# Optimization experiments

Measured on AMD Instinct MI355X. Metric: run time of the kernel, lower is better.

The kernel has to match this reference:

```python
import math
import jax, jax.numpy as jnp
from jax import lax

D_MODEL = 1024
BATCH = 16
SEQ = 2048
DEPTH = 4

GRID_W = 64
CTX_LEN = 256
HEAD_DIM = 64
ROPE_BASE = 10000.0
EPS = 1e-6
Q_BLOCK = 128
N_MOD = 6
D_FF = 4 * D_MODEL
N_EVEN = (DEPTH + 1) // 2
N_ODD = DEPTH // 2

GQA_Q_HEADS = 12
GQA_KV_HEADS = 4
GQA_GROUP = GQA_Q_HEADS // GQA_KV_HEADS
GQA_Q_W = GQA_Q_HEADS * HEAD_DIM
GQA_KV_W = GQA_KV_HEADS * HEAD_DIM
SSM_WIDTH = 256
SSM_GROUP = 16
SSM_GROUPS = SSM_WIDTH // SSM_GROUP
SSM_STATE = 64
SSM_DT_MIN = 0.001
SSM_DT_MAX = 0.1
EVEN_IN_W = GQA_Q_W + 2 * GQA_KV_W + SSM_WIDTH
EVEN_MIX_W = GQA_Q_W + SSM_WIDTH

MLA_HEADS = 8
MLA_Q_RANK = 512
MLA_KV_RANK = 256
MLA_NOPE = 64
MLA_ROPE = 32
MLA_QK = MLA_NOPE + MLA_ROPE
MLA_V = 64
NA_HEADS = 8
NA_W = NA_HEADS * HEAD_DIM
NA_WIN_R = 8
NA_WIN_C = 16
ODD_IN_W = MLA_Q_RANK + MLA_KV_RANK + MLA_ROPE + 3 * NA_W
ODD_MIX_W = MLA_HEADS * MLA_V + NA_W


def rms_norm(x, g):
    xf = x.astype(jnp.float32)
    y = xf * lax.rsqrt(jnp.mean(jnp.square(xf), axis=-1, keepdims=True) + EPS)
    return (y * g.astype(jnp.float32)).astype(x.dtype)


def modulate(x, g, shift, scale):
    return rms_norm(x, g) * (1 + scale) + shift


def axial_rope_tables(n_tokens, rot_dim):
    t = jnp.arange(n_tokens)
    rows = (t // GRID_W).astype(jnp.float32)
    cols = (t % GRID_W).astype(jnp.float32)
    axis_dim = rot_dim // 2
    freqs = ROPE_BASE ** (-jnp.arange(0, axis_dim, 2, dtype=jnp.float32) / axis_dim)
    ang_r = rows[:, None] * freqs
    ang_c = cols[:, None] * freqs
    ang = jnp.concatenate([ang_r, ang_r, ang_c, ang_c], axis=-1)
    return jnp.cos(ang), jnp.sin(ang)


def apply_axial_rope(x, cos, sin):
    xf = x.astype(jnp.float32)
    x1, x2, x3, x4 = jnp.split(xf, 4, axis=-1)
    rot = jnp.concatenate([-x2, x1, -x4, x3], axis=-1)
    return (xf * cos[:, None, :] + rot * sin[:, None, :]).astype(x.dtype)


def blocked_attention(q, k, v, scale):
    b, n = q.shape[:2]
    nb = n // Q_BLOCK
    qb = jnp.swapaxes(q.reshape((b, nb, Q_BLOCK) + q.shape[2:]), 0, 1)

    def one_block(qblk):
        s = jnp.einsum('bqkgd,bskd->bkgqs', qblk, k, preferred_element_type=jnp.float32) * scale
        p = jax.nn.softmax(s, axis=-1).astype(v.dtype)
        return jnp.einsum('bkgqs,bskd->bqkgd', p, v)

    out = lax.map(one_block, qb)
    return jnp.swapaxes(out, 0, 1).reshape((b, n) + out.shape[3:])


def s5_discretize(lam_re, lam_im, log_dt, b_re, b_im):
    f32 = jnp.float32
    lam_re, lam_im = lam_re.astype(f32), lam_im.astype(f32)
    dt = jnp.exp(log_dt.astype(f32))[:, None]
    mag = jnp.exp(lam_re * dt)
    a_re = mag * jnp.cos(lam_im * dt)
    a_im = mag * jnp.sin(lam_im * dt)
    den = jnp.square(lam_re) + jnp.square(lam_im)
    f_re = ((a_re - 1.0) * lam_re + a_im * lam_im) / den
    f_im = (a_im * lam_re - (a_re - 1.0) * lam_im) / den
    b_re, b_im = b_re.astype(f32), b_im.astype(f32)
    bb_re = f_re[..., None] * b_re - f_im[..., None] * b_im
    bb_im = f_re[..., None] * b_im + f_im[..., None] * b_re
    return a_re, a_im, bb_re, bb_im


def _complex_affine_combine(e1, e2):
    a1r, a1i, b1r, b1i = e1
    a2r, a2i, b2r, b2i = e2
    return (a2r * a1r - a2i * a1i, a2r * a1i + a2i * a1r,
            a2r * b1r - a2i * b1i + b2r, a2r * b1i + a2i * b1r + b2i)


def s5_scan(u, a_re, a_im, bb_re, bb_im, h0=None):
    n = u.shape[1]
    bu_re = jnp.einsum('bngp,gsp->bngs', u, bb_re)
    bu_im = jnp.einsum('bngp,gsp->bngs', u, bb_im)
    shape = (1, n) + a_re.shape
    ar = jnp.broadcast_to(a_re, shape)
    ai = jnp.broadcast_to(a_im, shape)
    p_re, p_im, h_re, h_im = lax.associative_scan(_complex_affine_combine, (ar, ai, bu_re, bu_im), axis=1)
    if h0 is not None:
        h0_re, h0_im = h0[0][:, None], h0[1][:, None]
        h_re = h_re + p_re * h0_re - p_im * h0_im
        h_im = h_im + p_re * h0_im + p_im * h0_re
    return h_re, h_im


def s5_readout(h_re, h_im, c_re, c_im):
    return jnp.einsum('bngs,gps->bngp', h_re, c_re) - jnp.einsum('bngs,gps->bngp', h_im, c_im)


def maybe_flip(t, d):
    return t[:, ::-1] if d == 1 else t


def s5_mixer(u_lat, u_ctx, lam_re, lam_im, log_dt, b_re, b_im, c_re, c_im, d_skip, w_glu, b_glu, need_ctx):
    f32 = jnp.float32
    out_dtype = u_lat.dtype

    def grouped(u):
        return u.astype(f32).reshape(u.shape[:2] + (SSM_GROUPS, SSM_GROUP))

    ul, uc = grouped(u_lat), grouped(u_ctx)
    d_g = d_skip.astype(f32).reshape(SSM_GROUPS, SSM_GROUP)
    y_lat = d_g * ul
    y_ctx = d_g * uc if need_ctx else None
    for d in range(2):
        a_re, a_im, bb_re, bb_im = s5_discretize(lam_re[d], lam_im[d], log_dt[d], b_re[d], b_im[d])
        cr, ci = c_re[d].astype(f32), c_im[d].astype(f32)
        hc_re, hc_im = s5_scan(maybe_flip(uc, d), a_re, a_im, bb_re, bb_im)
        hl_re, hl_im = s5_scan(maybe_flip(ul, d), a_re, a_im, bb_re, bb_im, h0=(hc_re[:, -1], hc_im[:, -1]))
        y_lat = y_lat + maybe_flip(s5_readout(hl_re, hl_im, cr, ci), d)
        if need_ctx:
            y_ctx = y_ctx + maybe_flip(s5_readout(hc_re, hc_im, cr, ci), d)
    wg, bg = w_glu.astype(f32), b_glu.astype(f32)

    def glu(y):
        y = jax.nn.gelu(y.reshape(y.shape[:2] + (SSM_WIDTH,)))
        return (y * jax.nn.sigmoid(y @ wg + bg)).astype(out_dtype)

    return glu(y_lat), (glu(y_ctx) if need_ctx else None)


def even_mixer(h_lat, h_ctx, w_in, w_out, g_q, g_k, lam_re, lam_im, log_dt, b_re, b_im, c_re, c_im,
               d_skip, w_glu, b_glu, need_ctx):
    b, n, _ = h_lat.shape
    n_ctx = h_ctx.shape[1]
    cos, sin = axial_rope_tables(n, HEAD_DIM)
    cuts = [GQA_Q_W, GQA_Q_W + GQA_KV_W, GQA_Q_W + 2 * GQA_KV_W]

    def project(h):
        t = h.shape[:2]
        q, k, v, u = jnp.split(h @ w_in, cuts, axis=-1)
        q = rms_norm(q.reshape(t + (GQA_Q_HEADS, HEAD_DIM)), g_q)
        k = rms_norm(k.reshape(t + (GQA_KV_HEADS, HEAD_DIM)), g_k)
        v = v.reshape(t + (GQA_KV_HEADS, HEAD_DIM))
        return q, k, v, u

    def grouped_q(q):
        return q.reshape(q.shape[:2] + (GQA_KV_HEADS, GQA_GROUP, HEAD_DIM))

    q_l, k_l, v_l, u_l = project(h_lat)
    q_c, k_c, v_c, u_c = project(h_ctx)
    q_l = apply_axial_rope(q_l, cos, sin)
    k_l = apply_axial_rope(k_l, cos, sin)
    scale = HEAD_DIM ** -0.5
    att_l = blocked_attention(grouped_q(q_l), jnp.concatenate([k_c, k_l], axis=1),
                              jnp.concatenate([v_c, v_l], axis=1), scale).reshape(b, n, GQA_Q_W)
    ssm_l, ssm_c = s5_mixer(u_l, u_c, lam_re, lam_im, log_dt, b_re, b_im, c_re, c_im, d_skip, w_glu, b_glu, need_ctx)
    out_l = jnp.concatenate([att_l, ssm_l], axis=-1) @ w_out
    out_c = None
    if need_ctx:
        att_c = blocked_attention(grouped_q(q_c), k_c, v_c, scale).reshape(b, n_ctx, GQA_Q_W)
        out_c = jnp.concatenate([att_c, ssm_c], axis=-1) @ w_out
    return out_l, out_c


def neighbourhood_attention(q, k, v, k_ctx, v_ctx, rpb, rows):
    b, n, h, dh = q.shape
    wr = min(NA_WIN_R, rows)
    n_loc = wr * NA_WIN_C
    scale = dh ** -0.5
    kg = k.reshape(b, rows, GRID_W, h, dh)
    vg = v.reshape(b, rows, GRID_W, h, dh)
    qg = jnp.swapaxes(q.reshape(b, rows, GRID_W, h, dh), 0, 1)
    row_start = jnp.clip(jnp.arange(rows) - wr // 2, 0, rows - wr)
    q_col = jnp.arange(GRID_W)
    col_idx = jnp.clip(q_col - NA_WIN_C // 2, 0, GRID_W - NA_WIN_C)[:, None] + jnp.arange(NA_WIN_C)
    col_bias = rpb[:, :, col_idx - q_col[:, None] + (NA_WIN_C - 1)]

    def one_row(args):
        r, q_row = args
        rs = row_start[r]
        kw = lax.dynamic_slice_in_dim(kg, rs, wr, axis=1)[:, :, col_idx]
        vw = lax.dynamic_slice_in_dim(vg, rs, wr, axis=1)[:, :, col_idx]
        bias = jnp.transpose(col_bias[:, rs + jnp.arange(wr) - r + (NA_WIN_R - 1)], (0, 2, 1, 3))
        s_loc = jnp.einsum('bqhd,bjqchd->bhqjc', q_row, kw, preferred_element_type=jnp.float32) * scale + bias
        s_ctx = jnp.einsum('bqhd,bshd->bhqs', q_row, k_ctx, preferred_element_type=jnp.float32) * scale
        s = jnp.concatenate([s_loc.reshape(b, h, GRID_W, n_loc), s_ctx], axis=-1)
        p = jax.nn.softmax(s, axis=-1).astype(v.dtype)
        p_loc = p[..., :n_loc].reshape(b, h, GRID_W, wr, NA_WIN_C)
        return (jnp.einsum('bhqjc,bjqchd->bqhd', p_loc, vw)
                + jnp.einsum('bhqs,bshd->bqhd', p[..., n_loc:], v_ctx))

    out = lax.map(one_row, (jnp.arange(rows), qg))
    return jnp.swapaxes(out, 0, 1).reshape(b, n, h * dh)


def odd_mixer(h_lat, h_ctx, w_in, w_out, g_cq, g_ckv, w_uq, w_ukv, g_mq, g_mk, g_nq, g_nk, rpb, need_ctx):
    b, n, _ = h_lat.shape
    n_ctx = h_ctx.shape[1]
    rows = n // GRID_W
    cos, sin = axial_rope_tables(n, MLA_ROPE)
    c1 = MLA_Q_RANK
    c2 = c1 + MLA_KV_RANK
    c3 = c2 + MLA_ROPE
    cuts = [c1, c2, c3, c3 + NA_W, c3 + 2 * NA_W]

    def project(h):
        t = h.shape[:2]
        cq, ckv, kr, nq, nk, nv = jnp.split(h @ w_in, cuts, axis=-1)
        q = (rms_norm(cq, g_cq) @ w_uq).reshape(t + (MLA_HEADS, MLA_QK))
        kv = (rms_norm(ckv, g_ckv) @ w_ukv).reshape(t + (MLA_HEADS, MLA_NOPE + MLA_V))
        k = jnp.concatenate([kv[..., :MLA_NOPE],
                             jnp.broadcast_to(kr[:, :, None, :], t + (MLA_HEADS, MLA_ROPE))], axis=-1)
        mla = (rms_norm(q, g_mq), rms_norm(k, g_mk), kv[..., MLA_NOPE:])
        na = (rms_norm(nq.reshape(t + (NA_HEADS, HEAD_DIM)), g_nq),
              rms_norm(nk.reshape(t + (NA_HEADS, HEAD_DIM)), g_nk),
              nv.reshape(t + (NA_HEADS, HEAD_DIM)))
        return mla, na

    def rope_tail(t):
# ... rest of the reference not shown
```

## Files before the change

### kernel.hip

```cpp
#include <hip/hip_runtime.h>
#include <hip/hip_cooperative_groups.h>
#include <cstdio>
namespace cg = cooperative_groups;

typedef unsigned short u16;
using bf16x8 = __attribute__((ext_vector_type(8))) short;
using f32x16 = __attribute__((ext_vector_type(16))) float;
using f32x4 = __attribute__((ext_vector_type(4))) float;
typedef __attribute__((ext_vector_type(2))) __bf16 bf2_t;
using u32x4 = __attribute__((ext_vector_type(4))) unsigned;
#define DI __device__ __forceinline__
#define MFMA32(a, b, c) __builtin_amdgcn_mfma_f32_32x32x16_bf16((a), (b), (c), 0, 0, 0)
#define MFMA16(a, b, c) __builtin_amdgcn_mfma_f32_16x16x32_bf16((a), (b), (c), 0, 0, 0)

#ifndef GPROBE
#define GPROBE -1
#endif
#ifndef DUP_MASK
#define DUP_MASK 0
#endif
#define DUPN(bit) (((DUP_MASK) >> (bit)) & 1 ? 2 : 1)
constexpr int NTHR = 256;
constexpr int NLAT = 32768, NTOK = 36864, SP = 2304;
constexpr float EPSF = 1e-6f;
// ... 543 lines not shown
          for (int i = 0; i < 8; ++i) {
            float cs = rt[2048 + ti * 8 + i], sn = rt[2560 + ti * 8 + i];
            float x1 = v[i], x2 = v[i + 8];
            v[i] = x1 * cs - x2 * sn;
            v[i + 8] = x2 * cs + x1 * sn;
          }
        }
        store16(dstb + (((size_t)b * 8 + ntile) * SP + pos) * 96 + 16 * sub, v);
      }
    }
    if (EPI == EPI_UKV) {
      const int cl = tid & 63, tg = tid >> 6;
      u16* drow = (u16*)(ws + O_MVT) + (((size_t)b * 8 + ntile) * 64 + cl) * SP + pos0;
      for (int tk = tg; tk < 16; tk += 4) {
        float y[8];
#pragma unroll
        for (int e = 0; e < 8; ++e) {
          const int R = m0 + tk * 8 + e;
          float2 ps = *(const float2*)(PS + (size_t)R * 8 + 4);
          float rstd = rsqrtf((ps.x + ps.y) * (1.f / 256.f) + EPSF);
          y[e] = Cs[(tk * 8 + e) * CP + 64 + cl] * rstd;
        }
        uint4 a; a.x = pack2(y[0], y[1]); a.y = pack2(y[2], y[3]); a.z = pack2(y[4], y[5]); a.w = pack2(y[6], y[7]);
        *(uint4*)(drow + tk * 8) = a;
      }
    }
  }
}

template <int EPI, int PROBE = 0>
DI void gemm_phase(const P& p, const u16* __restrict__ A, const u16* __restrict__ Bt, int K, int mt, int ntn, int band,
                           const EpiArgs& ea, char* smem) {
  const int tid = otid(), lane = tid & 63, w = tid >> 6, wm = w >> 1, wn = w & 1, r = lane & 31, h = lane >> 5;
  u16* As = (u16*)smem;
  u16* Bs = As + 2 * 9216;
  float* Cs = (float*)smem;
  const int total = mt * ntn;
  const int mper = mt >> 3;
  const int nk = K >> 6;
  const int lrow = tid >> 3, lkc = (tid & 7) * 8;
  for (int t = blockIdx.x; t < total; t += gridDim.x) {
    const int xcd = t & 7, L = t >> 3;
    const int bandsz = band * ntn;
    const int bi = L / bandsz, rr = L - bi * bandsz;
    const int full = (ntn >> 3) * (band * 8);
    int mi_, ni_;
    if (rr < full) { int ch = rr / (band * 8); int wv = rr - ch * (band * 8); mi_ = wv % band; ni_ = ch * 8 + wv / band; }
    else { int r2 = rr - full; mi_ = r2 % band; ni_ = (ntn >> 3) * 8 + r2 / band; }
    const int mtile = xcd * mper + bi * band + mi_;
    const int ntile = ni_;
    constexpr bool AFF = (EPI == EPI_EVEN_IN || EPI == EPI_ODD_IN || EPI == EPI_RELU2);
    float* rsb = (float*)(smem + 73728);
    if (AFF && tid < 128) {
      const float* ps = (const float*)(p.ws + OFF_PSN) + (size_t)(mtile * 128 + tid) * 8;
      float4 p0 = *(const float4*)ps, p1 = *(const float4*)(ps + 4);
      rsb[tid] = rsqrtf((p0.x + p0.y + p0.z + p0.w + p1.x + p1.y + p1.z + p1.w) * (1.f / 1024.f) + EPSF);
    }
    const u16* Ag = A + (size_t)(mtile * 128 + lrow) * K + lkc;
    const u16* Bg = Bt + (size_t)(ntile * 128 + lrow) * K + lkc;
    f32x16 acc[2][2];
#pragma unroll
    for (int a = 0; a < 2; ++a)
#pragma unroll
      for (int c = 0; c < 2; ++c)
#pragma unroll
        for (int i = 0; i < 16; ++i) acc[a][c][i] = 0.f;
    uint4 ra0_0, ra0_1, ra0_2, ra0_3, rb0_0, rb0_1, rb0_2, rb0_3, ra1_0, ra1_1, ra1_2, ra1_3, rb1_0, rb1_1, rb1_2, rb1_3;
#define G_LD1(S, i, kt_) ra##S##_##i = *(const uint4*)(Ag + (size_t)(32 * i) * K + (kt_) * 64); rb##S##_##i = *(const uint4*)(Bg + (size_t)(32 * i) * K + (kt_) * 64);
#define G_LOAD(S, kt_) { G_LD1(S, 0, kt_) G_LD1(S, 1, kt_) G_LD1(S, 2, kt_) G_LD1(S, 3, kt_) }
#define L_ST1(S, i, buf_) *(uint4*)(As + (buf_) * 9216 + (lrow + 32 * i) * 72 + lkc) = ra##S##_##i; *(uint4*)(Bs + (buf_) * 9216 + (lrow + 32 * i) * 72 + lkc) = rb##S##_##i;
#define L_STORE(S, buf_) { L_ST1(S, 0, buf_) L_ST1(S, 1, buf_) L_ST1(S, 2, buf_) L_ST1(S, 3, buf_) }
#define G_COMPUTE(buf_) { \
      const u16* as = As + (buf_) * 9216 + (wm * 64 + r) * 72 + h * 8; \
      const u16* bs = Bs + (buf_) * 9216 + (wn * 64 + r) * 72 + h * 8; \
      _Pragma("unroll") for (int kk = 0; kk < 4; ++kk) { \
        bf16x8 a0 = *(const bf16x8*)(as + kk * 16), a1 = *(const bf16x8*)(as + 32 * 72 + kk * 16); \
        bf16x8 b0 = *(const bf16x8*)(bs + kk * 16), b1 = *(const bf16x8*)(bs + 32 * 72 + kk * 16); \
        acc[0][0] = MFMA32(a0, b0, acc[0][0]); acc[0][1] = MFMA32(a0, b1, acc[0][1]); \
        acc[1][0] = MFMA32(a1, b0, acc[1][0]); acc[1][1] = MFMA32(a1, b1, acc[1][1]); } }
#define LDFRAG(P_, kk) P_##a0 = *(const bf16x8*)(as_ + (kk) * 16); P_##a1 = *(const bf16x8*)(as_ + 32 * 72 + (kk) * 16); \
                       P_##b0 = *(const bf16x8*)(bs_ + (kk) * 16); P_##b1 = *(const bf16x8*)(bs_ + 32 * 72 + (kk) * 16);
#define MFMA4(P_) acc[0][0] = MFMA32(P_##a0, P_##b0, acc[0][0]); acc[0][1] = MFMA32(P_##a0, P_##b1, acc[0][1]); \
                  acc[1][0] = MFMA32(P_##a1, P_##b0, acc[1][0]); acc[1][1] = MFMA32(P_##a1, P_##b1, acc[1][1]);
#define G_PIPE(buf_, SNEXT, nbuf_, dost_) { \
      const u16* as_ = As + (buf_) * 9216 + (wm * 64 + r) * 72 + h * 8; \
      const u16* bs_ = Bs + (buf_) * 9216 + (wn * 64 + r) * 72 + h * 8; \
      bf16x8 f_a0, f_a1, f_b0, f_b1, g_a0, g_a1, g_b0, g_b1; \
      LDFRAG(f_, 0) \
      LDFRAG(g_, 1) \
      __builtin_amdgcn_sched_barrier(0); \
      MFMA4(f_) if (dost_) { L_ST1(SNEXT, 0, nbuf_) } \
      __builtin_amdgcn_sched_barrier(0); \
      LDFRAG(f_, 2) \
      MFMA4(g_) if (dost_) { L_ST1(SNEXT, 1, nbuf_) } \
      __builtin_amdgcn_sched_barrier(0); \
      LDFRAG(g_, 3) \
      MFMA4(f_) if (dost_) { L_ST1(SNEXT, 2, nbuf_) } \
      __builtin_amdgcn_sched_barrier(0); \
      MFMA4(g_) if (dost_) { L_ST1(SNEXT, 3, nbuf_) } }
#define G_COMPUTE_NOLDS() { \
      _Pragma("unroll") for (int kk = 0; kk < 4; ++kk) { \
        acc[0][0] = MFMA32(pa0, pb0, acc[0][0]); acc[0][1] = MFMA32(pa0, pb1, acc[0][1]); \
        acc[1][0] = MFMA32(pa1, pb0, acc[1][0]); acc[1][1] = MFMA32(pa1, pb1, acc[1][1]); } }
    bf16x8 pa0 = *(const bf16x8*)(As + r * 72 + h * 8), pa1 = *(const bf16x8*)(As + (32 + r) * 72 + h * 8);
    bf16x8 pb0 = *(const bf16x8*)(Bs + r * 72 + h * 8), pb1 = *(const bf16x8*)(Bs + (32 + r) * 72 + h * 8);
    (void)pa0; (void)pa1; (void)pb0; (void)pb1;
    G_LOAD(0, 0);
    G_LOAD(1, 1);
    L_STORE(0, 0);
    __syncthreads();
    for (int kt = 0; kt < nk; kt += 2) {
      if (kt + 2 < nk) { G_LOAD(0, kt + 2); }
      { G_PIPE(0, 1, 1, true) }
      __syncthreads();
      if (kt + 3 < nk) { G_LOAD(1, kt + 3); }
      { const bool st_ = kt + 2 < nk; G_PIPE(1, 0, 0, st_) }
      __syncthreads();
    }
    if (AFF) {
      const int mrow_ = (mtile * 128 >= NLAT) ? 16 : ((mtile * 128) >> 11);
#pragma unroll
      for (int c = 0; c < 2; ++c) {
        const float swc = ea.sw[(size_t)mrow_ * ea.sw_stride + ntile * 128 + wn * 64 + c * 32 + r];
#pragma unroll
        for (int a = 0; a < 2; ++a)
#pragma unroll
          for (int i = 0; i < 16; ++i) {
            const int row = wm * 64 + a * 32 + (i & 3) + 8 * (i >> 2) + 4 * h;
            Cs[row * CP + wn * 64 + c * 32 + r] = acc[a][c][i] * rsb[row] + swc;
          }
      }
    } else {
#pragma unroll
      for (int a = 0; a < 2; ++a)
#pragma unroll
        for (int c = 0; c < 2; ++c)
#pragma unroll
          for (int i = 0; i < 16; ++i)
            Cs[(wm * 64 + a * 32 + (i & 3) + 8 * (i >> 2) + 4 * h) * CP + wn * 64 + c * 32 + r] = acc[a][c][i];
    }
    __syncthreads();
    epilogue<EPI>(p, ea, Cs, mtile, ntile);
    __syncthreads();
  }
}

template <int DQK, bool NA>
DI void attn_phase(const u16* __restrict__ Q, const u16* __restrict__ Kb, const u16* __restrict__ Vt, int HQ, int HK,
                           float scale, u16* __restrict__ mix, int coloff, bool do_ctx, const float* __restrict__ rpb, char* smem) {
  constexpr int KP = DQK + 8;
  constexpr int NKK = DQK / 16;
  constexpr int KCH = DQK / 32;
  const int tid = otid(), lane = tid & 63, w = tid >> 6, r = lane & 31, h = lane >> 5;
  u16* Ks = (u16*)smem;
  u16* Vs = (u16*)(smem + 13312);
  float* rpbs = (float*)(smem + 22528);
  const int grp_heads = HQ / HK;
  const int nqb = 16 + (do_ctx ? 2 : 0);
  const int upg = grp_heads * nqb;
  const int total = 16 * HK * upg;
  const float sl2 = scale * LOG2E;
  for (int u = blockIdx.x; u < total; u += gridDim.x) {
    const int xcd = u & 7, L = u >> 3;
    const int grp = (L / upg) * 8 + xcd, wi = L % upg;
    const int b = grp / HK, hk = grp % HK;
    const int hq = hk * grp_heads + wi / nqb, qb = wi % nqb;
    const bool lat = qb < 16;
    const int qpos0 = lat ? 256 + 128 * qb : 128 * (qb - 16);
    int ntiles = lat ? 36 : 4;
    int rs0 = 0, rw = 0, rsw = 0;
    if (NA && lat) {
      int r0 = 2 * qb;
      rs0 = min(max(r0 - 4, 0), 24);
      int rs1 = min(max(r0 + 1 - 4, 0), 24);
      ntiles = 4 + (rs1 + 8 - rs0);
      rw = r0 + (w >> 1);
      rsw = min(max(rw - 4, 0), 24);
    }
    const int qpos = qpos0 + w * 32 + r;
    bf16x8 qf[NKK];
    {
      const u16* qp = Q + (((size_t)b * HQ + hq) * SP + qpos) * DQK + 8 * h;
#pragma unroll
      for (int kk = 0; kk < NKK; ++kk) qf[kk] = *(const bf16x8*)(qp + 16 * kk);
    }
    f32x16 o0, o1;
#pragma unroll
    for (int i = 0; i < 16; ++i) { o0[i] = 0.f; o1[i] = 0.f; }
    float m = -1e30f, l = 0.f;
    const u16* kbase = Kb + ((size_t)b * HK + hk) * SP * DQK;
    const u16* vbase = Vt + ((size_t)b * HK + hk) * 64 * SP;
    uint4 rk0, rk1, rk2 = make_uint4(0, 0, 0, 0), rv0, rv1;
#define KPOS_OF(i) ((NA && lat && (i) >= 4) ? 256 + 64 * (rs0 + (i) - 4) : 64 * (i))
#define ATT_GLOAD(kp) do { \
      rk0 = *(const uint4*)(kbase + (size_t)(kp) * DQK + tid * 8); \
      rk1 = *(const uint4*)(kbase + (size_t)(kp) * DQK + (tid + 256) * 8); \
      if (KCH > 2) rk2 = *(const uint4*)(kbase + (size_t)(kp) * DQK + (tid + 512) * 8); \
      rv0 = *(const uint4*)(vbase + (size_t)(tid >> 3) * SP + (kp) + (tid & 7) * 8); \
      rv1 = *(const uint4*)(vbase + (size_t)((tid >> 3) + 32) * SP + (kp) + (tid & 7) * 8); } while (0)
    { const int kp0 = KPOS_OF(0); ATT_GLOAD(kp0); }
    for (int ti = 0; ti < ntiles; ++ti) {
      __syncthreads();
      { int c = tid; *(uint4*)(Ks + (c / (DQK / 8)) * KP + (c % (DQK / 8)) * 8) = rk0; }
      { int c = tid + 256; *(uint4*)(Ks + (c / (DQK / 8)) * KP + (c % (DQK / 8)) * 8) = rk1; }
      if (KCH > 2) { int c = tid + 512; *(uint4*)(Ks + (c / (DQK / 8)) * KP + (c % (DQK / 8)) * 8) = rk2; }
      *(uint4*)(Vs + (tid >> 3) * 72 + (tid & 7) * 8) = rv0;
      *(uint4*)(Vs + ((tid >> 3) + 32) * 72 + (tid & 7) * 8) = rv1;
      if (NA && ti == 0) { for (int q = tid; q < 465; q += NTHR) rpbs[q] = rpb[hq * 465 + q]; }
      __syncthreads();
      if (ti + 1 < ntiles) { const int kp1 = KPOS_OF(ti + 1); ATT_GLOAD(kp1); }
      bool active = true;
      int jrow = 0;
      if (NA && lat && ti >= 4) { jrow = rs0 + ti - 4; active = (jrow >= rsw) && (jrow < rsw + 8); }
      if (active) {
        f32x16 s0, s1;
#pragma unroll
        for (int i = 0; i < 16; ++i) { s0[i] = 0.f; s1[i] = 0.f; }
#pragma unroll
        for (int kk = 0; kk < NKK; ++kk) {
          bf16x8 k0 = *(const bf16x8*)(Ks + r * KP + 16 * kk + 8 * h);
          bf16x8 k1 = *(const bf16x8*)(Ks + (32 + r) * KP + 16 * kk + 8 * h);
          s0 = MFMA32(k0, qf[kk], s0);
          s1 = MFMA32(k1, qf[kk], s1);
        }
        if (NA && lat && ti >= 4) {
          const int qc = (w & 1) * 32 + r;
          const int cs = min(max(qc - 8, 0), 48);
          const float* brow = rpbs + (jrow - rw + 7) * 31 + (15 - qc);
#pragma unroll
          for (int i = 0; i < 16; ++i) {
            int kc0 = (i & 3) + 8 * (i >> 2) + 4 * h, kc1 = kc0 + 32;
            bool v0 = (kc0 >= cs) && (kc0 < cs + 16), v1 = (kc1 >= cs) && (kc1 < cs + 16);
            float b0 = v0 ? brow[kc0] : 0.f, b1 = v1 ? brow[kc1] : 0.f;
            s0[i] = v0 ? (s0[i] * sl2 + b0 * LOG2E) : -1e30f;
            s1[i] = v1 ? (s1[i] * sl2 + b1 * LOG2E) : -1e30f;
          }
        } else {
#pragma unroll
          for (int i = 0; i < 16; ++i) { s0[i] *= sl2; s1[i] *= sl2; }
        }
        float tm = s0[0];
#pragma unroll
        for (int i = 1; i < 16; ++i) tm = fmaxf(tm, s0[i]);
#pragma unroll
        for (int i = 0; i < 16; ++i) tm = fmaxf(tm, s1[i]);
        tm = fmaxf(tm, __shfl_xor(tm, 32));
        const float mn = fmaxf(m, tm);
        const float alpha = __builtin_amdgcn_exp2f(m - mn);
        m = mn;
        float ps = 0.f;
#pragma unroll
        for (int i = 0; i < 16; ++i) { s0[i] = __builtin_amdgcn_exp2f(s0[i] - mn); ps += s0[i]; s1[i] = __builtin_amdgcn_exp2f(s1[i] - mn); ps += s1[i]; }
        l = l * alpha + ps;
#pragma unroll
        for (int i = 0; i < 16; ++i) { o0[i] *= alpha; o1[i] *= alpha; }
#pragma unroll
        for (int kt = 0; kt < 2; ++kt) {
#pragma unroll
          for (int sp = 0; sp < 2; ++sp) {
            u32x4 pu;
            pu[0] = pack2(kt ? s1[8 * sp + 0] : s0[8 * sp + 0], kt ? s1[8 * sp + 1] : s0[8 * sp + 1]);
            pu[1] = pack2(kt ? s1[8 * sp + 2] : s0[8 * sp + 2], kt ? s1[8 * sp + 3] : s0[8 * sp + 3]);
            pu[2] = pack2(kt ? s1[8 * sp + 4] : s0[8 * sp + 4], kt ? s1[8 * sp + 5] : s0[8 * sp + 5]);
            pu[3] = pack2(kt ? s1[8 * sp + 6] : s0[8 * sp + 6], kt ? s1[8 * sp + 7] : s0[8 * sp + 7]);
            const bf16x8 pfv = __builtin_bit_cast(bf16x8, pu);
            const int ko = 32 * kt + 16 * sp + 4 * h;
            const uint2 a0 = *(const uint2*)(Vs + r * 72 + ko), a1 = *(const uint2*)(Vs + r * 72 + ko + 8);
            const uint2 c0 = *(const uint2*)(Vs + (32 + r) * 72 + ko), c1 = *(const uint2*)(Vs + (32 + r) * 72 + ko + 8);
            u32x4 vau, vbu;
            vau[0] = a0.x; vau[1] = a0.y; vau[2] = a1.x; vau[3] = a1.y;
            vbu[0] = c0.x; vbu[1] = c0.y; vbu[2] = c1.x; vbu[3] = c1.y;
            const bf16x8 vav = __builtin_bit_cast(bf16x8, vau), vbv = __builtin_bit_cast(bf16x8, vbu);
            o0 = MFMA32(vav, pfv, o0);
            o1 = MFMA32(vbv, pfv, o1);
          }
        }
      }
    }
    l += __shfl_xor(l, 32);
    const float inv = 1.f / l;
    const int R = tok_row(b, qpos);
    u16* op = mix + (size_t)R * 1024 + coloff + hq * 64 + 4 * h;
#pragma unroll
    for (int g4 = 0; g4 < 4; ++g4) {
      uint2 a, c;
      a.x = pack2(o0[4 * g4] * inv, o0[4 * g4 + 1] * inv); a.y = pack2(o0[4 * g4 + 2] * inv, o0[4 * g4 + 3] * inv);
      c.x = pack2(o1[4 * g4] * inv, o1[4 * g4 + 1] * inv); c.y = pack2(o1[4 * g4 + 2] * inv, o1[4 * g4 + 3] * inv);
      *(uint2*)(op + 8 * g4) = a;
      *(uint2*)(op + 32 + 8 * g4) = c;
    }
  }
  __syncthreads();
}

DI void s5_pass1(const P& p, int j, char* smem) {
  const int tid = otid(), lane = tid & 63, w = tid >> 6;
  const float* U = (const float*)(p.ws + E_U);
  float2* E = (float2*)(p.ws + E_E);
  const float2* SA = (const float2*)(p.ws + OFF_SA);
  const float* SBB = (const float*)(p.ws + OFF_SBB);
  float* us = (float*)smem + w * 1024;
  for (int item = blockIdx.x; item < 4608; item += gridDim.x) {
    const int unit = item * 4 + w;
    const int c = unit % 36; const int t1 = unit / 36; const int dir = t1 & 1; const int t2 = t1 >> 1; const int g = t2 & 15; const int b = t2 >> 4;
#pragma unroll
    for (int i = 0; i < 4; ++i) {
      int idx = lane + 64 * i; int step = idx >> 2, quad = idx & 3;
      int tau = 64 * c + step;
      int pos = dir ? (tau < 256 ? 255 - tau : 2559 - tau) : tau;
      int row = tok_row(b, pos);
      *(float4*)(us + step * 16 + quad * 4) = *(const float4*)(U + (size_t)row * 256 + 16 * g + 4 * quad);
    }
    const int tidx = ((j * 2 + dir) * 16 + g) * 64 + lane;
    const float2 a = SA[tidx];
    float bbr[16], bbi[16];
#pragma unroll
    for (int q = 0; q < 4; ++q) {
      float4 t = *(const float4*)(SBB + (size_t)tidx * 32 + 4 * q); bbr[4 * q] = t.x; bbr[4 * q + 1] = t.y; bbr[4 * q + 2] = t.z; bbr[4 * q + 3] = t.w;
      float4 t2_ = *(const float4*)(SBB + (size_t)tidx * 32 + 16 + 4 * q); bbi[4 * q] = t2_.x; bbi[4 * q + 1] = t2_.y; bbi[4 * q + 2] = t2_.z; bbi[4 * q + 3] = t2_.w;
    }
    __builtin_amdgcn_wave_barrier();
    float hr = 0.f, hi = 0.f;
#pragma unroll 4
    for (int step = 0; step < 64; ++step) {
      float bur = 0.f, bui = 0.f;
#pragma unroll
      for (int q = 0; q < 4; ++q) {
        float4 uv = *(const float4*)(us + step * 16 + 4 * q);
        bur += bbr[4 * q] * uv.x + bbr[4 * q + 1] * uv.y + bbr[4 * q + 2] * uv.z + bbr[4 * q + 3] * uv.w;
        bui += bbi[4 * q] * uv.x + bbi[4 * q + 1] * uv.y + bbi[4 * q + 2] * uv.z + bbi[4 * q + 3] * uv.w;
      }
      float nr = a.x * hr - a.y * hi + bur;
      float ni = a.x * hi + a.y * hr + bui;
      hr = nr; hi = ni;
    }
    E[((((size_t)b * 16 + g) * 2 + dir) * 36 + c) * 64 + lane] = make_float2(hr, hi);
    __syncthreads();
  }
}

DI void s5_pass2(const P& p, int j, char* smem) {
  const int tid = otid(), lane = tid & 63, w = tid >> 6;
  const float* U = (const float*)(p.ws + E_U);
  const float2* E = (const float2*)(p.ws + E_E);
  const float2* SA = (const float2*)(p.ws + OFF_SA);
  const float2* SAL = (const float2*)(p.ws + OFF_SAL);
  const float* SBB = (const float*)(p.ws + OFF_SBB);
  u16* YG = (u16*)(p.ws + E_YG);
  char* wb = smem + w * 12544;
  float* us = (float*)wb; u16* Hs = (u16*)(wb + 4096); float* ys = (float*)(wb + 4096 + 4352);
  const int pcol = lane & 15, fq = lane >> 4;
  for (int item = blockIdx.x; item < 4608; item += gridDim.x) {
    const int Pc = item % 36; const int t1 = item / 36; const int gp = t1 & 7; const int b = t1 >> 3;
    const int g = gp * 2 + (w >> 1), dir = w & 1;
#pragma unroll
    for (int i = 0; i < 4; ++i) {
      int idx = lane + 64 * i; int k = idx >> 2, quad = idx & 3;
      int lt = dir ? 63 - k : k;
      int row = tok_row(b, 64 * Pc + lt);
      *(float4*)(us + k * 16 + quad * 4) = *(const float4*)(U + (size_t)row * 256 + 16 * g + 4 * quad);
    }
    const int tidx = ((j * 2 + dir) * 16 + g) * 64 + lane;
    const float2 a = SA[tidx], aL = SAL[tidx];
    float bbr[16], bbi[16];
#pragma unroll
    for (int q = 0; q < 4; ++q) {
      float4 t = *(const float4*)(SBB + (size_t)tidx * 32 + 4 * q); bbr[4 * q] = t.x; bbr[4 * q + 1] = t.y; bbr[4 * q + 2] = t.z; bbr[4 * q + 3] = t.w;
      float4 t2_ = *(const float4*)(SBB + (size_t)tidx * 32 + 16 + 4 * q); bbi[4 * q] = t2_.x; bbi[4 * q + 1] = t2_.y; bbi[4 * q + 2] = t2_.z; bbi[4 * q + 3] = t2_.w;
    }
    const int c = dir ? (Pc < 4 ? 3 - Pc : 39 - Pc) : Pc;
    float hr = 0.f, hi = 0.f;
    {
      const float2* Eb = E + ((((size_t)b * 16 + g) * 2 + dir) * 36) * 64 + lane;
      for (int cc = 0; cc < c; ++cc) {
        float2 e = Eb[(size_t)cc * 64];
        float nr = aL.x * hr - aL.y * hi + e.x;
        float ni = aL.x * hi + aL.y * hr + e.y;
        hr = nr; hi = ni;
      }
    }
    bf16x8 cf[4];
    {
      const size_t cbase = ((size_t)((j * 2 + dir) * 16 + g) * 16 + pcol) * 64;
#pragma unroll
      for (int ks = 0; ks < 4; ++ks) {
        const float* src = (ks < 2 ? p.c_re : p.c_im) + cbase + 32 * (ks & 1) + 8 * fq;
        float4 t0 = *(const float4*)src, t1_ = *(const float4*)(src + 4);
        const float sg = ks < 2 ? 1.f : -1.f;
        u32x4 cu;
        cu[0] = pack2(sg * t0.x, sg * t0.y); cu[1] = pack2(sg * t0.z, sg * t0.w);
        cu[2] = pack2(sg * t1_.x, sg * t1_.y); cu[3] = pack2(sg * t1_.z, sg * t1_.w);
        cf[ks] = __builtin_bit_cast(bf16x8, cu);
      }
    }
    __builtin_amdgcn_wave_barrier();
#pragma unroll 1
    for (int sub = 0; sub < 4; ++sub) {
#pragma unroll 4
      for (int k16 = 0; k16 < 16; ++k16) {
        const int k = sub * 16 + k16;
        float bur = 0.f, bui = 0.f;
#pragma unroll
        for (int q = 0; q < 4; ++q) {
          float4 uv = *(const float4*)(us + k * 16 + 4 * q);
          bur += bbr[4 * q] * uv.x + bbr[4 * q + 1] * uv.y + bbr[4 * q + 2] * uv.z + bbr[4 * q + 3] * uv.w;
          bui += bbi[4 * q] * uv.x + bbi[4 * q + 1] * uv.y + bbi[4 * q + 2] * uv.z + bbi[4 * q + 3] * uv.w;
        }
        float nr = a.x * hr - a.y * hi + bur;
        float ni = a.x * hi + a.y * hr + bui;
        hr = nr; hi = ni;
        Hs[k16 * 136 + lane] = f2bf(hr);
        Hs[k16 * 136 + 64 + lane] = f2bf(hi);
      }
      __builtin_amdgcn_wave_barrier();
      f32x4 acc = {0.f, 0.f, 0.f, 0.f};
#pragma unroll
      for (int ks = 0; ks < 4; ++ks) {
        bf16x8 af = *(const bf16x8*)(Hs + pcol * 136 + 32 * ks + 8 * fq);
        acc = MFMA16(af, cf[ks], acc);
      }
#pragma unroll
      for (int jj = 0; jj < 4; ++jj) {
        int k = sub * 16 + 4 * fq + jj;
        int lt = dir ? 63 - k : k;
        ys[lt * 16 + pcol] = acc[jj];
      }
      __builtin_amdgcn_wave_barrier();
    }
    __syncthreads();
#pragma unroll
    for (int i = 0; i < 8; ++i) {
      int idx = tid + 256 * i; int gi = idx >> 10, lt = (idx >> 4) & 63, pp = idx & 15;
      const char* w0 = smem + (2 * gi) * 12544; const char* w1 = smem + (2 * gi + 1) * 12544;
      const int gg = gp * 2 + gi;
      float y = ((const float*)(w0 + 8448))[lt * 16 + pp] + ((const float*)(w1 + 8448))[lt * 16 + pp]
              + p.ssm_d[j * 256 + 16 * gg + pp] * ((const float*)w0)[lt * 16 + pp];
      float t = 0.7978845608028654f * (y + 0.044715f * y * y * y);
      float ge = 0.5f * y * (1.f + tanhf(t));
      int row = tok_row(b, 64 * Pc + lt);
      YG[(size_t)row * 256 + 16 * gg + pp] = f2bf(ge);
    }
    __syncthreads();
  }
}

__global__ void __launch_bounds__(NTHR, 2) fwd_megakernel(P p) {
  __shared__ __attribute__((aligned(16))) char smem[SMEM_BYTES];
  cg::grid_group grid = cg::this_grid();
  char* ws = p.ws;
  float* XC = (float*)(ws + OFF_XC);
  u16* ABUF = (u16*)(ws + OFF_ABUF);
  const float* modv = (const float*)(ws + OFF_MODV);

  __shared__ uint4 xb_words;
  unsigned* barw = (unsigned*)(ws + OFF_BAR);
  if (threadIdx.x == 0) xb_words = make_uint4(0u, 0u, 0u, 0u);
  if (blockIdx.x == 0) { for (int i = threadIdx.x; i < XCD_BAR_WORDS; i += NTHR) barw[i] = 0u; }
  for (int dd = 0; dd < DUPN(3); ++dd) prologue(p, smem);
  grid.sync();
  XcdBarrier xb = xcd_barrier_post(barw, (volatile LAS unsigned*)&xb_words);

  float* PSN = (float*)(ws + OFF_PSN);
  float* SW1 = (float*)(ws + OFF_SW1);
  float* SW2 = (float*)(ws + OFF_SW2);
  norm_phase(p.x, p.ctx, p.g_norm1, modv, 0, 1, NTOK, ABUF, PSN);
  for (int l = 0; l < 4; ++l) {
    const int jj = l >> 1;
    if (l & 1) sw_items(modv + (size_t)l * 17 * 6144, (const u16*)(ws + OFF_OIN + jj * SZ_OIN), 2432, SW1 + (size_t)l * 17 * 2560, 2560);
    else sw_items(modv + (size_t)l * 17 * 6144, (const u16*)(ws + OFF_EIN + jj * SZ_EIN), 1536, SW1 + (size_t)l * 17 * 2560, 2560);
  }
  GSYNC();

  for (int layer = 0; layer < 4; ++layer) {
    const int j = layer >> 1;
    const bool need_ctx = layer < 3;
    const float* xs_lat = layer == 0 ? p.x : p.out;
    const float* xs_ctx = layer == 0 ? p.ctx : XC;
    const float* modl = modv + (size_t)layer * 17 * 6144;
    EpiArgs ea{};
    ea.j = j; ea.gate = modl + 2 * 1024; ea.src_lat = xs_lat; ea.src_ctx = xs_ctx; ea.dst_lat = p.out; ea.dst_ctx = XC;
    ea.sw = SW1 + (size_t)layer * 17 * 2560; ea.sw_stride = 2560;
    ea.ng = p.g_norm2 + layer * 1024; ea.nscale = modl + 4 * 1024; ea.xg_dst = (u16*)(ws + OFF_XG2);

    if ((layer & 1) == 0) {
      for (int dd = 0; dd < DUPN(0); ++dd) gemm_phase<EPI_EVEN_IN>(p, ABUF, (const u16*)(ws + OFF_EIN + j * SZ_EIN), 1024, 288, 12, 6, ea, smem);
      GSYNC();
      for (int dd = 0; dd < DUPN(2); ++dd) s5_pass1(p, j, smem);
      for (int dd = 0; dd < DUPN(1); ++dd) attn_phase<64, false>((const u16*)(ws + E_Q), (const u16*)(ws + E_K), (const u16*)(ws + E_VT), 12, 4, 0.125f, ABUF, 0, need_ctx, nullptr, smem);
      ff_convert(p, layer, smem);
      GSYNC();
      for (int dd = 0; dd < DUPN(2); ++dd) s5_pass2(p, j, smem);
      sw_items(modl + 3 * 1024, (const u16*)(ws + OFF_FF1), 4096, SW2 + (size_t)layer * 17 * 4096, 4096);
      GSYNC();
      for (int dd = 0; dd < DUPN(0); ++dd) gemm_phase<EPI_GLU>(p, (const u16*)(ws + E_YG), (const u16*)(ws + OFF_GLU + j * SZ_GLU), 256, 288, 2, 6, ea, smem);
      GSYNC();
    } else {
      for (int dd = 0; dd < DUPN(0); ++dd) gemm_phase<EPI_ODD_IN>(p, ABUF, (const u16*)(ws + OFF_OIN + j * SZ_OIN), 1024, 288, 19, 6, ea, smem);
      GSYNC();
      for (int dd = 0; dd < DUPN(0); ++dd) gemm_phase<EPI_UQ>(p, (const u16*)(ws + O_CQ), (const u16*)(ws + OFF_UQ + j * SZ_UQ), 512, 288, 8, 6, ea, smem);
      for (int dd = 0; dd < DUPN(0); ++dd) gemm_phase<EPI_UKV>(p, (const u16*)(ws + O_CKV), (const u16*)(ws + OFF_UKV + j * SZ_UKV), 256, 288, 8, 6, ea, smem);
      for (int dd = 0; dd < DUPN(1); ++dd) attn_phase<64, true>((const u16*)(ws + O_NQ), (const u16*)(ws + O_NK), (const u16*)(ws + O_NVT), 8, 8, 0.125f, ABUF, 512, need_ctx,
                           p.rpb + (size_t)j * 8 * 465, smem);
      ff_convert(p, layer, smem);
      GSYNC();
      for (int dd = 0; dd < DUPN(1); ++dd) attn_phase<96, false>((const u16*)(ws + O_MQ), (const u16*)(ws + O_MK), (const u16*)(ws + O_MVT), 8, 8, 0.10206207261596577f, ABUF, 0,
                            need_ctx, nullptr, smem);
      sw_items(modl + 3 * 1024, (const u16*)(ws + OFF_FF1), 4096, SW2 + (size_t)layer * 17 * 4096, 4096);
      GSYNC();
    }
    const int mt = need_ctx ? 288 : 256;
    const int band = need_ctx ? 6 : 8;
    gemm_phase<EPI_RESID>(p, ABUF, (const u16*)(ws + ((layer & 1) ? OFF_OOUT : OFF_EOUT) + j * SZ_SQ), 1024, mt, 8, band, ea, smem);
    GSYNC();
    ea.sw = SW2 + (size_t)layer * 17 * 4096; ea.sw_stride = 4096;
    for (int dd = 0; dd < DUPN(0); ++dd) gemm_phase<EPI_RELU2>(p, (const u16*)(ws + OFF_XG2), (const u16*)(ws + OFF_FF1), 1024, mt, 32, band, ea, smem);
    GSYNC();
    ea.gate = modl + 5 * 1024; ea.src_lat = p.out; ea.src_ctx = XC;
    ea.ng = layer < 3 ? p.g_norm1 + (layer + 1) * 1024 : nullptr; ea.xg_dst = ABUF;
    ea.nscale = modv + (size_t)(layer + 1) * 17 * 6144 + 1 * 1024;
    gemm_phase<EPI_RESID>(p, (const u16*)(ws + OFF_H), (const u16*)(ws + OFF_FF2), 4096, mt, 8, band, ea, smem);
    GSYNC();
  }
  if (GPROBE >= 0) {
    EpiArgs ed{}; ed.j = 0;
    gemm_phase<EPI_RELU2, (GPROBE < 0 ? 0 : GPROBE)>(p, (const u16*)(ws + OFF_ABUF), (const u16*)(ws + OFF_FF1), 1024, 288, 32, 6, ed, smem);
  }
}

extern "C" void kernel_launch(void* const* d_in, const int* in_sizes, int n_in, void* d_out, int out_size, void* d_ws, size_t ws_size,
                              hipStream_t stream) {
  static int grid_blocks = 0;
  if (!grid_blocks) {
    int dev = 0, cus = 0, per_cu = 0;
    hipGetDevice(&dev);
    hipDeviceGetAttribute(&cus, hipDeviceAttributeMultiprocessorCount, dev);
    hipOccupancyMaxActiveBlocksPerMultiprocessor(&per_cu, fwd_megakernel, NTHR, 0);
    if (per_cu > 2) per_cu = 2;
    if (per_cu < 1) per_cu = 1;
    grid_blocks = cus * per_cu;
    grid_blocks &= ~7;
  }
  P p{};
  const float** f = (const float**)&p;
  for (int i = 0; i < 35; ++i) f[i] = (const float*)d_in[i];
  p.out = (float*)d_out;
  p.ws = (char*)d_ws;
  void* args[] = {&p};
  hipError_t e = hipLaunchCooperativeKernel((void*)fwd_megakernel, dim3(grid_blocks), dim3(NTHR), args, 0, stream);
  if (e != hipSuccess) fprintf(stderr, "cooperative launch failed: %s (grid %d)\n", hipGetErrorString(e), grid_blocks);
}
```

Before: 8.690 ms.

## Double-buffer attention K/V tiles, lazy softmax rescale, MFMA-based S5 input projection

Attention now double-buffers K/V tiles in shared memory with one barrier per tile, prefetching two tiles ahead. The online softmax only rescales the accumulator when the running max grows past a threshold, and folds the score scale into an FMA before exp2. The S5 scans replace per-step scalar dot products of B·u with 16x16 MFMAs into shared memory, using a bf16 hi/lo split of u to keep precision. The D skip term also moves into pass 2. This raises shared-memory use per block and may affect occupancy; the lazy rescale and bf16 B weights change numerics slightly.

Measured after the change: 8.413 ms. 1.03x faster.

```diff
diff --git a/kernel.hip b/kernel.hip
--- a/kernel.hip
+++ b/kernel.hip
@@ -719,9 +719,8 @@
   constexpr int NKK = DQK / 16;
   constexpr int KCH = DQK / 32;
   const int tid = otid(), lane = tid & 63, w = tid >> 6, r = lane & 31, h = lane >> 5;
-  u16* Ks = (u16*)smem;
-  u16* Vs = (u16*)(smem + 13312);
-  float* rpbs = (float*)(smem + 22528);
+  constexpr int STG = 64 * KP * 2 + 64 * 72 * 2;
+  float* rpbs = (float*)(smem + 2 * STG);
   const int grp_heads = HQ / HK;
   const int nqb = 16 + (do_ctx ? 2 : 0);
   const int upg = grp_heads * nqb;
@@ -765,17 +764,23 @@
       if (KCH > 2) rk2 = *(const uint4*)(kbase + (size_t)(kp) * DQK + (tid + 512) * 8); \
       rv0 = *(const uint4*)(vbase + (size_t)(tid >> 3) * SP + (kp) + (tid & 7) * 8); \
       rv1 = *(const uint4*)(vbase + (size_t)((tid >> 3) + 32) * SP + (kp) + (tid & 7) * 8); } while (0)
+#define ATT_LSTORE(buf_) do { u16* Ks_ = (u16*)(smem + (buf_) * STG); u16* Vs_ = (u16*)(smem + (buf_) * STG + 64 * KP * 2); \
+      { int c = tid; *(uint4*)(Ks_ + (c / (DQK / 8)) * KP + (c % (DQK / 8)) * 8) = rk0; } \
+      { int c = tid + 256; *(uint4*)(Ks_ + (c / (DQK / 8)) * KP + (c % (DQK / 8)) * 8) = rk1; } \
+      if (KCH > 2) { int c = tid + 512; *(uint4*)(Ks_ + (c / (DQK / 8)) * KP + (c % (DQK / 8)) * 8) = rk2; } \
+      *(uint4*)(Vs_ + (tid >> 3) * 72 + (tid & 7) * 8) = rv0; \
+      *(uint4*)(Vs_ + ((tid >> 3) + 32) * 72 + (tid & 7) * 8) = rv1; } while (0)
     { const int kp0 = KPOS_OF(0); ATT_GLOAD(kp0); }
+    __syncthreads();
+    ATT_LSTORE(0);
+    if (NA) { for (int q = tid; q < 465; q += NTHR) rpbs[q] = rpb[hq * 465 + q]; }
+    if (ntiles > 1) { const int kp1 = KPOS_OF(1); ATT_GLOAD(kp1); }
+    __syncthreads();
     for (int ti = 0; ti < ntiles; ++ti) {
-      __syncthreads();
-      { int c = tid; *(uint4*)(Ks + (c / (DQK / 8)) * KP + (c % (DQK / 8)) * 8) = rk0; }
-      { int c = tid + 256; *(uint4*)(Ks + (c / (DQK / 8)) * KP + (c % (DQK / 8)) * 8) = rk1; }
-      if (KCH > 2) { int c = tid + 512; *(uint4*)(Ks + (c / (DQK / 8)) * KP + (c % (DQK / 8)) * 8) = rk2; }
-      *(uint4*)(Vs + (tid >> 3) * 72 + (tid & 7) * 8) = rv0;
-      *(uint4*)(Vs + ((tid >> 3) + 32) * 72 + (tid & 7) * 8) = rv1;
-      if (NA && ti == 0) { for (int q = tid; q < 465; q += NTHR) rpbs[q] = rpb[hq * 465 + q]; }
-      __syncthreads();
-      if (ti + 1 < ntiles) { const int kp1 = KPOS_OF(ti + 1); ATT_GLOAD(kp1); }
+      if (ti + 1 < ntiles) ATT_LSTORE((ti + 1) & 1);
+      if (ti + 2 < ntiles) { const int kp2 = KPOS_OF(ti + 2); ATT_GLOAD(kp2); }
+      const u16* Ks = (const u16*)(smem + (ti & 1) * STG);
+      const u16* Vs = (const u16*)(smem + (ti & 1) * STG + 64 * KP * 2);
       bool active = true;
       int jrow = 0;
       if (NA && lat && ti >= 4) { jrow = rs0 + ti - 4; active = (jrow >= rsw) && (jrow < rsw + 8); }
@@ -802,25 +807,29 @@
             s0[i] = v0 ? (s0[i] * sl2 + b0 * LOG2E) : -1e30f;
             s1[i] = v1 ? (s1[i] * sl2 + b1 * LOG2E) : -1e30f;
           }
-        } else {
-#pragma unroll
-          for (int i = 0; i < 16; ++i) { s0[i] *= sl2; s1[i] *= sl2; }
         }
+        const float sc = (NA && lat && ti >= 4) ? 1.f : sl2;
         float tm = s0[0];
 #pragma unroll
         for (int i = 1; i < 16; ++i) tm = fmaxf(tm, s0[i]);
 #pragma unroll
         for (int i = 0; i < 16; ++i) tm = fmaxf(tm, s1[i]);
-        tm = fmaxf(tm, __shfl_xor(tm, 32));
-        const float mn = fmaxf(m, tm);
-        const float alpha = __builtin_amdgcn_exp2f(m - mn);
-        m = mn;
+        tm = fmaxf(tm, __shfl_xor(tm, 32)) * sc;
+        if (__any(tm > m + 8.f)) {
+          const float mn = fmaxf(m, tm);
+          const float alpha = __builtin_amdgcn_exp2f(m - mn);
+          m = mn;
+          l *= alpha;
+#pragma unroll
+          for (int i = 0; i < 16; ++i) { o0[i] *= alpha; o1[i] *= alpha; }
+        }
         float ps = 0.f;
 #pragma unroll
-        for (int i = 0; i < 16; ++i) { s0[i] = __builtin_amdgcn_exp2f(s0[i] - mn); ps += s0[i]; s1[i] = __builtin_amdgcn_exp2f(s1[i] - mn); ps += s1[i]; }
-        l = l * alpha + ps;
-#pragma unroll
-        for (int i = 0; i < 16; ++i) { o0[i] *= alpha; o1[i] *= alpha; }
+        for (int i = 0; i < 16; ++i) {
+          s0[i] = __builtin_amdgcn_exp2f(__builtin_fmaf(s0[i], sc, -m)); ps += s0[i];
+          s1[i] = __builtin_amdgcn_exp2f(__builtin_fmaf(s1[i], sc, -m)); ps += s1[i];
+        }
+        l += ps;
 #pragma unroll
         for (int kt = 0; kt < 2; ++kt) {
 #pragma unroll
@@ -843,6 +852,7 @@
           }
         }
       }
+      __syncthreads();
     }
     l += __shfl_xor(l, 32);
     const float inv = 1.f / l;
@@ -860,50 +870,71 @@
   __syncthreads();
 }
 
+DI void s5_bfrags(const float* __restrict__ SBB, int tbase, int lane, bf16x8* bfrag) {
+  const int col = lane & 15, fq = lane >> 4;
+#pragma unroll
+  for (int nt = 0; nt < 8; ++nt) {
+    const float* src = SBB + (size_t)(tbase + 16 * (nt & 3) + col) * 32 + (nt >> 2) * 16 + 8 * (fq & 1);
+    float4 t0 = *(const float4*)src, t1 = *(const float4*)(src + 4);
+    u32x4 cu;
+    cu[0] = pack2(t0.x, t0.y); cu[1] = pack2(t0.z, t0.w); cu[2] = pack2(t1.x, t1.y); cu[3] = pack2(t1.z, t1.w);
+    bfrag[nt] = __builtin_bit_cast(bf16x8, cu);
+  }
+}
+DI void s5_bu16(const float* __restrict__ urow, int lane, const bf16x8* bfrag, float* Bus) {
+  const int col = lane & 15, fq = lane >> 4;
+  float4 u0 = *(const float4*)(urow + 8 * (fq & 1)), u1 = *(const float4*)(urow + 8 * (fq & 1) + 4);
+  float uv[8] = {u0.x, u0.y, u0.z, u0.w, u1.x, u1.y, u1.z, u1.w};
+  u32x4 au;
+#pragma unroll
+  for (int q = 0; q < 4; ++q) {
+    float h0 = bf2f(f2bf(uv[2 * q])), h1 = bf2f(f2bf(uv[2 * q + 1]));
+    float x0 = fq < 2 ? uv[2 * q] : uv[2 * q] - h0;
+    float x1 = fq < 2 ? uv[2 * q + 1] : uv[2 * q + 1] - h1;
+    au[q] = pack2(x0, x1);
+  }
+  const bf16x8 af = __builtin_bit_cast(bf16x8, au);
+  f32x4 a0 = {0.f, 0.f, 0.f, 0.f}, a1 = a0, a2 = a0, a3 = a0, a4 = a0, a5 = a0, a6 = a0, a7 = a0;
+  a0 = MFMA16(af, bfrag[0], a0); a1 = MFMA16(af, bfrag[1], a1); a2 = MFMA16(af, bfrag[2], a2); a3 = MFMA16(af, bfrag[3], a3);
+  a4 = MFMA16(af, bfrag[4], a4); a5 = MFMA16(af, bfrag[5], a5); a6 = MFMA16(af, bfrag[6], a6); a7 = MFMA16(af, bfrag[7], a7);
+  asm volatile("s_nop 15\n\ts_nop 15" : "+v"(a0), "+v"(a1), "+v"(a2), "+v"(a3), "+v"(a4), "+v"(a5), "+v"(a6), "+v"(a7));
+#define BUS_ST(nt_, A_) _Pragma("unroll") for (int jj = 0; jj < 4; ++jj) Bus[(4 * fq + jj) * 132 + 16 * (nt_) + col] = A_[jj];
+  BUS_ST(0, a0) BUS_ST(1, a1) BUS_ST(2, a2) BUS_ST(3, a3) BUS_ST(4, a4) BUS_ST(5, a5) BUS_ST(6, a6) BUS_ST(7, a7)
+}
+
 DI void s5_pass1(const P& p, int j, char* smem) {
   const int tid = otid(), lane = tid & 63, w = tid >> 6;
   const float* U = (const float*)(p.ws + E_U);
   float2* E = (float2*)(p.ws + E_E);
   const float2* SA = (const float2*)(p.ws + OFF_SA);
   const float* SBB = (const float*)(p.ws + OFF_SBB);
-  float* us = (float*)smem + w * 1024;
+  float* Bus = (float*)(smem + w * 16896);
   for (int item = blockIdx.x; item < 4608; item += gridDim.x) {
     const int unit = item * 4 + w;
     const int c = unit % 36; const int t1 = unit / 36; const int dir = t1 & 1; const int t2 = t1 >> 1; const int g = t2 & 15; const int b = t2 >> 4;
-#pragma unroll
-    for (int i = 0; i < 4; ++i) {
-      int idx = lane + 64 * i; int step = idx >> 2, quad = idx & 3;
-      int tau = 64 * c + step;
-      int pos = dir ? (tau < 256 ? 255 - tau : 2559 - tau) : tau;
-      int row = tok_row(b, pos);
-      *(float4*)(us + step * 16 + quad * 4) = *(const float4*)(U + (size_t)row * 256 + 16 * g + 4 * quad);
-    }
-    const int tidx = ((j * 2 + dir) * 16 + g) * 64 + lane;
-    const float2 a = SA[tidx];
-    float bbr[16], bbi[16];
-#pragma unroll
-    for (int q = 0; q < 4; ++q) {
-      float4 t = *(const float4*)(SBB + (size_t)tidx * 32 + 4 * q); bbr[4 * q] = t.x; bbr[4 * q + 1] = t.y; bbr[4 * q + 2] = t.z; bbr[4 * q + 3] = t.w;
-      float4 t2_ = *(const float4*)(SBB + (size_t)tidx * 32 + 16 + 4 * q); bbi[4 * q] = t2_.x; bbi[4 * q + 1] = t2_.y; bbi[4 * q + 2] = t2_.z; bbi[4 * q + 3] = t2_.w;
-    }
-    __builtin_amdgcn_wave_barrier();
+    const int tbase = ((j * 2 + dir) * 16 + g) * 64;
+    const float2 a = SA[tbase + lane];
+    bf16x8 bfrag[8];
+    s5_bfrags(SBB, tbase, lane, bfrag);
     float hr = 0.f, hi = 0.f;
-#pragma unroll 4
-    for (int step = 0; step < 64; ++step) {
-      float bur = 0.f, bui = 0.f;
-#pragma unroll
-      for (int q = 0; q < 4; ++q) {
-        float4 uv = *(const float4*)(us + step * 16 + 4 * q);
-        bur += bbr[4 * q] * uv.x + bbr[4 * q + 1] * uv.y + bbr[4 * q + 2] * uv.z + bbr[4 * q + 3] * uv.w;
-        bui += bbi[4 * q] * uv.x + bbi[4 * q + 1] * uv.y + bbi[4 * q + 2] * uv.z + bbi[4 * q + 3] * uv.w;
-      }
-      float nr = a.x * hr - a.y * hi + bur;
-      float ni = a.x * hi + a.y * hr + bui;
-      hr = nr; hi = ni;
+#pragma unroll 1
+    for (int sub = 0; sub < 4; ++sub) {
+      const int tau = 64 * c + sub * 16 + (lane & 15);
+      const int pos = dir ? (tau < 256 ? 255 - tau : 2559 - tau) : tau;
+      s5_bu16(U + (size_t)tok_row(b, pos) * 256 + 16 * g, lane, bfrag, Bus);
+      asm volatile("s_waitcnt lgkmcnt(0)" ::: "memory");
+#pragma unroll
+      for (int k16 = 0; k16 < 16; ++k16) {
+        const float bur = Bus[k16 * 132 + lane], bui = Bus[k16 * 132 + 64 + lane];
+        const float nr = a.x * hr - a.y * hi + bur;
+        const float ni = a.x * hi + a.y * hr + bui;
+        hr = nr; hi = ni;
+      }
+      asm volatile("s_waitcnt lgkmcnt(0)" ::: "memory");
     }
     E[((((size_t)b * 16 + g) * 2 + dir) * 36 + c) * 64 + lane] = make_float2(hr, hi);
-    __syncthreads();
-  }
+  }
+  __syncthreads();
 }
 
 DI void s5_pass2(const P& p, int j, char* smem) {
@@ -914,27 +945,16 @@
   const float2* SAL = (const float2*)(p.ws + OFF_SAL);
   const float* SBB = (const float*)(p.ws + OFF_SBB);
   u16* YG = (u16*)(p.ws + E_YG);
-  char* wb = smem + w * 12544;
-  float* us = (float*)wb; u16* Hs = (u16*)(wb + 4096); float* ys = (float*)(wb + 4096 + 4352);
+  char* wb = smem + w * 16896;
+  float* Bus = (float*)wb; u16* Hs = (u16*)(wb + 8448); float* ys = (float*)(wb + 8448 + 4352);
   const int pcol = lane & 15, fq = lane >> 4;
   for (int item = blockIdx.x; item < 4608; item += gridDim.x) {
     const int Pc = item % 36; const int t1 = item / 36; const int gp = t1 & 7; const int b = t1 >> 3;
     const int g = gp * 2 + (w >> 1), dir = w & 1;
-#pragma unroll
-    for (int i = 0; i < 4; ++i) {
-      int idx = lane + 64 * i; int k = idx >> 2, quad = idx & 3;
-      int lt = dir ? 63 - k : k;
-      int row = tok_row(b, 64 * Pc + lt);
-      *(float4*)(us + k * 16 + quad * 4) = *(const float4*)(U + (size_t)row * 256 + 16 * g + 4 * quad);
-    }
-    const int tidx = ((j * 2 + dir) * 16 + g) * 64 + lane;
-    const float2 a = SA[tidx], aL = SAL[tidx];
-    float bbr[16], bbi[16];
-#pragma unroll
-    for (int q = 0; q < 4; ++q) {
-      float4 t = *(const float4*)(SBB + (size_t)tidx * 32 + 4 * q); bbr[4 * q] = t.x; bbr[4 * q + 1] = t.y; bbr[4 * q + 2] = t.z; bbr[4 * q + 3] = t.w;
-      float4 t2_ = *(const float4*)(SBB + (size_t)tidx * 32 + 16 + 4 * q); bbi[4 * q] = t2_.x; bbi[4 * q + 1] = t2_.y; bbi[4 * q + 2] = t2_.z; bbi[4 * q + 3] = t2_.w;
-    }
+    const int tbase = ((j * 2 + dir) * 16 + g) * 64;
+    const float2 a = SA[tbase + lane], aL = SAL[tbase + lane];
+    bf16x8 bfrag[8];
+    s5_bfrags(SBB, tbase, lane, bfrag);
     const int c = dir ? (Pc < 4 ? 3 - Pc : 39 - Pc) : Pc;
     float hr = 0.f, hi = 0.f;
     {
@@ -960,26 +980,25 @@
         cf[ks] = __builtin_bit_cast(bf16x8, cu);
       }
     }
-    __builtin_amdgcn_wave_barrier();
+    const float dsk = p.ssm_d[j * 256 + 16 * g + pcol];
 #pragma unroll 1
     for (int sub = 0; sub < 4; ++sub) {
-#pragma unroll 4
+      {
+        const int k = sub * 16 + (lane & 15);
+        const int lt = dir ? 63 - k : k;
+        s5_bu16(U + (size_t)tok_row(b, 64 * Pc + lt) * 256 + 16 * g, lane, bfrag, Bus);
+      }
+      asm volatile("s_waitcnt lgkmcnt(0)" ::: "memory");
+#pragma unroll
       for (int k16 = 0; k16 < 16; ++k16) {
-        const int k = sub * 16 + k16;
-        float bur = 0.f, bui = 0.f;
-#pragma unroll
-        for (int q = 0; q < 4; ++q) {
-          float4 uv = *(const float4*)(us + k * 16 + 4 * q);
-          bur += bbr[4 * q] * uv.x + bbr[4 * q + 1] * uv.y + bbr[4 * q + 2] * uv.z + bbr[4 * q + 3] * uv.w;
-          bui += bbi[4 * q] * uv.x + bbi[4 * q + 1] * uv.y + bbi[4 * q + 2] * uv.z + bbi[4 * q + 3] * uv.w;
-        }
-        float nr = a.x * hr - a.y * hi + bur;
-        float ni = a.x * hi + a.y * hr + bui;
+        const float bur = Bus[k16 * 132 + lane], bui = Bus[k16 * 132 + 64 + lane];
+        const float nr = a.x * hr - a.y * hi + bur;
+        const float ni = a.x * hi + a.y * hr + bui;
         hr = nr; hi = ni;
         Hs[k16 * 136 + lane] = f2bf(hr);
         Hs[k16 * 136 + 64 + lane] = f2bf(hi);
       }
-      __builtin_amdgcn_wave_barrier();
+      asm volatile("s_waitcnt lgkmcnt(0)" ::: "memory");
       f32x4 acc = {0.f, 0.f, 0.f, 0.f};
 #pragma unroll
       for (int ks = 0; ks < 4; ++ks) {
@@ -988,20 +1007,21 @@
       }
 #pragma unroll
       for (int jj = 0; jj < 4; ++jj) {
-        int k = sub * 16 + 4 * fq + jj;
-        int lt = dir ? 63 - k : k;
-        ys[lt * 16 + pcol] = acc[jj];
-      }
-      __builtin_amdgcn_wave_barrier();
+        const int k = sub * 16 + 4 * fq + jj;
+        const int lt = dir ? 63 - k : k;
+        float yv = acc[jj];
+        if (dir == 0) yv += dsk * U[(size_t)tok_row(b, 64 * Pc + lt) * 256 + 16 * g + pcol];
+        ys[lt * 16 + pcol] = yv;
+      }
+      asm volatile("s_waitcnt lgkmcnt(0)" ::: "memory");
     }
     __syncthreads();
 #pragma unroll
     for (int i = 0; i < 8; ++i) {
       int idx = tid + 256 * i; int gi = idx >> 10, lt = (idx >> 4) & 63, pp = idx & 15;
-      const char* w0 = smem + (2 * gi) * 12544; const char* w1 = smem + (2 * gi + 1) * 12544;
+      const char* w0 = smem + (2 * gi) * 16896; const char* w1 = smem + (2 * gi + 1) * 16896;
       const int gg = gp * 2 + gi;
-      float y = ((const float*)(w0 + 8448))[lt * 16 + pp] + ((const float*)(w1 + 8448))[lt * 16 + pp]
-              + p.ssm_d[j * 256 + 16 * gg + pp] * ((const float*)w0)[lt * 16 + pp];
+      float y = ((const float*)(w0 + 12800))[lt * 16 + pp] + ((const float*)(w1 + 12800))[lt * 16 + pp];
       float t = 0.7978845608028654f * (y + 0.044715f * y * y * y);
       float ge = 0.5f * y * (1.f + tanhf(t));
       int row = tok_row(b, 64 * Pc + lt);
```
